# Kernel tuning notes

Measured on AMD Instinct MI355X. Metric: run time of the kernel, lower is better.

Reference implementation:

```python
import math
import jax
import jax.numpy as jnp
from jax import lax


D_MODEL = 2048
BATCH = 16
SEQ = 2048
DEPTH = 4

GRID_W = 64
CTX_LEN = 256
HEAD_DIM = 64
N_BRANCH = 4
MIX_W = D_MODEL // N_BRANCH
NA_HEADS = MIX_W // HEAD_DIM
NA_ROWS = 8
NA_COLS = 16
DIFF_HEADS = MIX_W // (2 * HEAD_DIM)
DIFF_V_DIM = 2 * HEAD_DIM
SWA_HEADS = MIX_W // HEAD_DIM
SWA_KV_HEADS = 2
SWA_GROUP = SWA_HEADS // SWA_KV_HEADS
SWA_WINDOW = 128
POOL_WINDOWS = (2, 4, 8, 16)
POOL_GROUP_W = MIX_W // len(POOL_WINDOWS)
D_FF = -(-(8 * D_MODEL) // (3 * 256)) * 256
Q_BLOCK = 128
ROPE_BASE = 10000.0
NORM_EPS = 1e-6
MASK_VALUE = -1e30
ATTN_SCALE = HEAD_DIM ** -0.5
PROJ_SIZES = (MIX_W, MIX_W, MIX_W, MIX_W, MIX_W, MIX_W, MIX_W, SWA_KV_HEADS * HEAD_DIM, SWA_KV_HEADS * HEAD_DIM, MIX_W, N_BRANCH * D_MODEL)
PROJ_W = sum(PROJ_SIZES)


def rmsnorm(x, g):
    xf = x.astype(jnp.float32)
    y = xf * lax.rsqrt(jnp.mean(xf * xf, axis=-1, keepdims=True) + NORM_EPS)
    return (y * g.astype(jnp.float32)).astype(x.dtype)


def modulate(x, shift, scale):
    return x * (1 + scale) + shift


def split_heads(t, shape):
    return t.reshape(t.shape[:-1] + shape)


def split_cols(t):
    offsets = []
    acc = 0
    for s in PROJ_SIZES[:-1]:
        acc += s
        offsets.append(acc)
    return jnp.split(t, offsets, axis=-1)


def rope_tables(seq):
    t = jnp.arange(seq)
    pos = jnp.stack([t // GRID_W, t % GRID_W], axis=-1).astype(jnp.float32)
    n_freq = HEAD_DIM // 4
    inv = ROPE_BASE ** (-jnp.arange(n_freq, dtype=jnp.float32) / n_freq)
    ang = pos[:, :, None] * inv
    return jnp.cos(ang), jnp.sin(ang)


def rope2d(x, cos, sin):
    n_mid = x.ndim - 3
    cs_shape = (cos.shape[0],) + (1,) * n_mid + cos.shape[1:]
    cos = cos.reshape(cs_shape).astype(x.dtype)
    sin = sin.reshape(cs_shape).astype(x.dtype)
    xs = x.reshape(x.shape[:-1] + (2, 2, HEAD_DIM // 4))
    x0, x1 = xs[..., 0, :], xs[..., 1, :]
    out = jnp.stack([x0 * cos - x1 * sin, x1 * cos + x0 * sin], axis=-2)
    return out.reshape(x.shape)


def neighbourhood_attention(q, k, v, kc, vc, rpb):
    B_, S, H, dh = q.shape
    rows = S // GRID_W
    kr = min(NA_ROWS, rows)
    r = jnp.arange(rows)
    row_idx = jnp.clip(r - kr // 2, 0, rows - kr)[:, None] + jnp.arange(kr)[None, :]
    dr = row_idx - r[:, None] + (NA_ROWS - 1)
    col = jnp.arange(GRID_W)
    col_start = jnp.clip(col - NA_COLS // 2, 0, GRID_W - NA_COLS)
    col_mask = (col[None, :] >= col_start[:, None]) & (col[None, :] < col_start[:, None] + NA_COLS)
    dc = jnp.clip(col[None, :] - col[:, None], -(NA_COLS - 1), NA_COLS - 1) + (NA_COLS - 1)
    bias = rpb[:, dr[:, None, :, None], dc[None, :, None, :]]
    qg = q.reshape(B_, rows, GRID_W, H, dh)
    kg = k.reshape(B_, rows, GRID_W, H, dh)[:, row_idx]
    vg = v.reshape(B_, rows, GRID_W, H, dh)[:, row_idx]
    s = jnp.einsum('brqhd,brkwhd->bhrqkw', qg, kg).astype(jnp.float32) * ATTN_SCALE + bias[None].astype(jnp.float32)
    s = jnp.where(col_mask[:, None, :], s, MASK_VALUE)
    n_lat = kr * GRID_W
    s = s.reshape(B_, H, rows, GRID_W, n_lat)
    sc = jnp.einsum('brqhd,bchd->bhrqc', qg, kc).astype(jnp.float32) * ATTN_SCALE
    p = jax.nn.softmax(jnp.concatenate([s, sc], axis=-1), axis=-1).astype(v.dtype)
    p_lat = p[..., :n_lat].reshape(B_, H, rows, GRID_W, kr, GRID_W)
    o = jnp.einsum('bhrqkw,brkwhd->brqhd', p_lat, vg) + jnp.einsum('bhrqc,bchd->brqhd', p[..., n_lat:], vc)
    return o.reshape(B_, S, H * dh)


def diff_attention_latent(q, k, v, kc, vc, lam):
    B_, S = q.shape[:2]
    nb = S // Q_BLOCK
    qb = jnp.moveaxis(q.reshape((B_, nb, Q_BLOCK) + q.shape[2:]), 1, 0)

    def block(qblk):
        s = jnp.einsum('bqhid,bkhid->bhiqk', qblk, k)
        sc = jnp.einsum('bqhid,bchid->bhiqc', qblk, kc)
        p = jax.nn.softmax(jnp.concatenate([s, sc], axis=-1).astype(jnp.float32) * ATTN_SCALE, axis=-1)
        a = (p[:, :, 0] - lam * p[:, :, 1]).astype(v.dtype)
        return jnp.einsum('bhqk,bkhe->bqhe', a[..., :S], v) + jnp.einsum('bhqc,bche->bqhe', a[..., S:], vc)

    o = lax.map(block, qb)
    return jnp.moveaxis(o, 0, 1).reshape((B_, S) + v.shape[2:])


def diff_attention_ctx(q, k, v, lam):
    s = jnp.einsum('bqhid,bkhid->bhiqk', q, k).astype(jnp.float32) * ATTN_SCALE
    p = jax.nn.softmax(s, axis=-1)
    a = (p[:, :, 0] - lam * p[:, :, 1]).astype(v.dtype)
    return jnp.einsum('bhqk,bkhe->bqhe', a, v)


def diff_output(o, g, lam_init):
    return (rmsnorm(o, g) * (1.0 - lam_init)).reshape(o.shape[:2] + (-1,))


def window_attention(q, k, v, kc, vc, sink):
    B_, S = q.shape[:2]
    W = SWA_WINDOW
    nb = S // W

    def bands(t):
        tp = jnp.pad(t, ((0, 0), (W, W), (0, 0), (0, 0))).reshape((B_, nb + 2, W) + t.shape[2:])
        return jnp.concatenate([tp[:, :-2], tp[:, 1:-1], tp[:, 2:]], axis=2)

    kb, vb = bands(k), bands(v)
    qb = q.reshape((B_, nb, W) + q.shape[2:])
    i = jnp.arange(W)
    j = jnp.arange(3 * W)
    n = jnp.arange(nb)
    rel = j[None, :] - W - i[:, None]
    kpos = n[:, None] * W - W + j[None, :]
    valid = (jnp.abs(rel) <= W)[None] & ((kpos >= 0) & (kpos < S))[:, None, :]
    s = jnp.einsum('bnqkgd,bnjkd->bnkgqj', qb, kb).astype(jnp.float32) * ATTN_SCALE
    s = jnp.where(valid[None, :, None, None], s, MASK_VALUE)
    sc = jnp.einsum('bnqkgd,bckd->bnkgqc', qb, kc).astype(jnp.float32) * ATTN_SCALE
    snk = jnp.broadcast_to(sink.astype(jnp.float32)[None, None, :, :, None, None], s.shape[:-1] + (1,))
    p = jax.nn.softmax(jnp.concatenate([s, sc, snk], axis=-1), axis=-1).astype(v.dtype)
    n_lat = 3 * W
    n_ctx = kc.shape[1]
    o = jnp.einsum('bnkgqj,bnjkd->bnqkgd', p[..., :n_lat], vb) + jnp.einsum('bnkgqc,bckd->bnqkgd', p[..., n_lat:n_lat + n_ctx], vc)
    return o.reshape(B_, S, -1)


def ctx_attention(q, k, v, sink=None):
    B_, L = q.shape[:2]
    s = jnp.einsum('bqkgd,bckd->bkgqc', q, k).astype(jnp.float32) * ATTN_SCALE
    if sink is not None:
        snk = jnp.broadcast_to(sink.astype(jnp.float32)[None, :, :, None, None], s.shape[:-1] + (1,))
        s = jnp.concatenate([s, snk], axis=-1)
    p = jax.nn.softmax(s, axis=-1)[..., :L].astype(v.dtype)
    o = jnp.einsum('bkgqc,bckd->bqkgd', p, v)
    return o.reshape(B_, L, -1)


def pool_mixer(u, w_grp, scale):
    B_, T, _ = u.shape
    ug = u.reshape(B_, T, len(POOL_WINDOWS), POOL_GROUP_W).astype(jnp.float32)
    cs = jnp.concatenate([jnp.zeros_like(ug[:, :1]), jnp.cumsum(ug, axis=1)], axis=1)
    t = jnp.arange(T)
    means = []
    for g, w in enumerate(POOL_WINDOWS):
        lo = jnp.clip(t - w // 2, 0, T)
        hi = jnp.clip(t - w // 2 + w, 0, T)
        cnt = (hi - lo).astype(jnp.float32)[None, :, None]
        means.append((cs[:, hi, g] - cs[:, lo, g]) / cnt)
    pooled = jnp.stack(means, axis=2)
    d = (pooled - ug).astype(u.dtype)
    mixed = jnp.einsum('btgc,gce->btge', d, w_grp)
    return mixed.reshape(B_, T, MIX_W) * scale


def merge_branches(outs, gate_logits, w_br, w_o):
    B_, T = gate_logits.shape[:2]
    gates = jax.nn.sigmoid(gate_logits).reshape(B_, T, N_BRANCH, D_MODEL)
    acc = gates[:, :, 0] * (outs[0] @ w_br[0])
    for n in range(1, N_BRANCH):
        acc = acc + gates[:, :, n] * (outs[n] @ w_br[n])
    return acc @ w_o


def swiglu(h, wg, wu, wd):
    return (jax.nn.silu(h @ wg) * (h @ wu)) @ wd


def setup_inputs(seed: int = 0) -> dict:
    key = jax.random.key(seed)
    ks = jax.random.split(key, 32)
    f32 = jnp.float32
    L = DEPTH
    D = D_MODEL

    def nrm(k, shape, scale):
        return jax.random.normal(k, shape, f32) * scale

    return {
        'x': nrm(ks[0], (BATCH, SEQ, D), 1.0),
        'c': nrm(ks[1], (BATCH, D), 1.0),
        'ctx': nrm(ks[2], (BATCH, CTX_LEN, D), 1.0),
        'c_ctx': nrm(ks[3], (D,), 1.0),
        'w_ada': nrm(ks[4], (L, D, 6 * D), 0.5 * D ** -0.5),
        'b_ada': nrm(ks[5], (L, 6 * D), 0.02),
        'norm_mix': 1.0 + nrm(ks[6], (L, D), 0.02),
        'norm_ffn': 1.0 + nrm(ks[7], (L, D), 0.02),
        'w_in': nrm(ks[8], (L, D, PROJ_W), D ** -0.5),
        'a_q_norm': 1.0 + nrm(ks[9], (L, HEAD_DIM), 0.02),
        'a_k_norm': 1.0 + nrm(ks[10], (L, HEAD_DIM), 0.02),
        'a_rpb': nrm(ks[11], (L, NA_HEADS, 2 * NA_ROWS - 1, 2 * NA_COLS - 1), 0.1),
        'b_q_norm': 1.0 + nrm(ks[12], (L, HEAD_DIM), 0.02),
        'b_k_norm': 1.0 + nrm(ks[13], (L, HEAD_DIM), 0.02),
        'b_lam_q1': nrm(ks[14], (L, HEAD_DIM), 0.1),
        'b_lam_k1': nrm(ks[15], (L, HEAD_DIM), 0.1),
        'b_lam_q2': nrm(ks[16], (L, HEAD_DIM), 0.1),
        'b_lam_k2': nrm(ks[17], (L, HEAD_DIM), 0.1),
        'b_subln': 1.0 + nrm(ks[18], (L, DIFF_V_DIM), 0.02),
        'c_q_norm': 1.0 + nrm(ks[19], (L, HEAD_DIM), 0.02),
        'c_k_norm': 1.0 + nrm(ks[20], (L, HEAD_DIM), 0.02),
        'c_sink': nrm(ks[21], (L, SWA_HEADS), 0.5),
        'd_w': nrm(ks[22], (L, len(POOL_WINDOWS), POOL_GROUP_W, POOL_GROUP_W), POOL_GROUP_W ** -0.5),
        'd_scale': 1.0 + nrm(ks[23], (L, MIX_W), 0.1),
        'w_branch': nrm(ks[24], (L, N_BRANCH, MIX_W, D), MIX_W ** -0.5),
        'w_out': nrm(ks[25], (L, D, D), D ** -0.5),
        'w_ffn_gate': nrm(ks[26], (L, D, D_FF), D ** -0.5),
        'w_ffn_up': nrm(ks[27], (L, D, D_FF), D ** -0.5),
        'w_ffn_down': nrm(ks[28], (L, D_FF, D), D_FF ** -0.5),
    }

# ... rest of the reference not shown
```

## Files before the change

kernel.hip:

```cpp
#ifndef HOST_EMU
#include <hip/hip_runtime.h>
#endif
#include <cstdio>
#include <cstdint>
#include <cmath>
#include <cstring>

#ifndef CFG_D
#define CFG_D 2048
#endif
#ifndef CFG_B
#define CFG_B 16
#endif
#ifndef CFG_S
#define CFG_S 2048
#endif
#ifndef CFG_L
#define CFG_L 4
#endif
#ifndef CFG_CL
#define CFG_CL 256
#endif
constexpr int D = CFG_D, NB = CFG_B, S = CFG_S, NL = CFG_L, CL = CFG_CL;
constexpr int GW = 64, HDIM = 64, MIXW = D / 4, NAH = MIXW / 64, DFH = MIXW / 128, SWH = MIXW / 64, SKV = 2, SG = SWH / SKV;
// ... 939 lines not shown
    const float sk = sink[hq] * L2E, mnew = fmaxf(m, sk), corr = __builtin_amdgcn_exp2f(m - mnew);
    lt = lt * corr + __builtin_amdgcn_exp2f(sk - mnew);
    at_store<64>(O + (size_t)mq * D + 2 * MIXW + 64 * hq, Oa, corr / lt, hh);
}
template <bool CTXQ>
__device__ __forceinline__ void attn_na_unit(LAS unsigned char* lds, const bf16* QKV, const bf16* VT, bf16* O, int b, int head, int rg, const float* rpb, const float* qgain, const F2* RT, int tid, int wave, int lane) {
    asm volatile("" : "+v"(tid), "+v"(lane));
    int koff, voff; at_lane_offsets<64>(lane, koff, voff);
    const int r = lane & 31, hh = lane >> 5, qg = wave & 1, gr = 4 * rg + (wave >> 1);
    const int qc = 32 * qg + r;
    const int mq = (CTXQ ? M_LAT + b * CL : b * S) + gr * GW + qc;
    bf16x8 Qf[4]; at_loadq(Qf, QKV + (size_t)mq * NQKV + C_AQ + 64 * head + 8 * hh, qgain, false, 0, RT, hh);
    f32x16 Oa[2];
#pragma unroll
    for (int bb = 0; bb < 2; ++bb)
#pragma unroll
        for (int i = 0; i < 16; ++i) Oa[bb][i] = 0.f;
    float m = 0.f, l = 0.f; f32x16 negm;
#pragma unroll
    for (int i = 0; i < 16; ++i) negm[i] = 0.f;
    int klo = 0, nlat = 0, rsw = 0;
    if (!CTXQ) { klo = 4 * rg - NAR / 2; klo = klo < 0 ? 0 : (klo > ROWS - NAR ? ROWS - NAR : klo); int kl3 = 4 * rg + 3 - NAR / 2; kl3 = kl3 < 0 ? 0 : (kl3 > ROWS - NAR ? ROWS - NAR : kl3); nlat = kl3 + NAR - klo;
        rsw = gr - NAR / 2; rsw = rsw < 0 ? 0 : (rsw > ROWS - NAR ? ROWS - NAR : rsw); }
    const int NT = nlat + CL / 64;
    const int kcol = C_AK + 64 * head, vcol = C_AV + 64 * head;
    StageRegs<1, 64> R;
    constexpr int NA_TBL = 73728, NA_TROW = 132;
    static_assert(2 * AT_STAGE <= NA_TBL && NA_TBL + (2 * NAR - 1) * NA_TROW * 4 <= RING_BYTES, "NA bias table");
    __syncthreads();
    if (!CTXQ) for (int i = tid; i < (2 * NAR - 1) * (2 * NAC - 1); i += NTHR) { const int dr_ = i / (2 * NAC - 1), ix_ = i - dr_ * (2 * NAC - 1);
        *(LAS float*)(lds + NA_TBL + (dr_ * NA_TROW + 48 + ix_) * 4) = rpb[head * (2 * NAR - 1) * (2 * NAC - 1) + i] * L2E; }
    const int btl = NA_TBL + (15 + 4 * hh - qc + 48) * 4;
    at_load<1, 64>(R, QKV, nlat > 0 ? b * S + klo * GW : M_LAT + b * CL, kcol, vcol, tid);
    at_write<1, 64>(lds, R, tid);
    __syncthreads();
    for (int j = 0; j < NT; ++j) {
        if (j + 1 < NT) { const int jn = j + 1; at_load<1, 64>(R, QKV, jn < nlat ? b * S + (klo + jn) * GW : M_LAT + b * CL + 64 * (jn - nlat), kcol, vcol, tid); }
        const int kr = klo + j; const bool lat = j < nlat;
        if (!lat || (kr >= rsw && kr < rsw + NAR))
            at_compute<64, 1>(lds + (j & 1) * AT_STAGE, 0, Qf, Oa, m, l, negm, lane, koff, voff, lat, qc, (int)(size_t)lds + btl + (kr - gr + NAR - 1) * NA_TROW * 4, nullptr);
        if (j + 1 < NT) at_write<1, 64>(lds + ((j + 1) & 1) * AT_STAGE, R, tid);
        __syncthreads();
    }
    const float lt = l + __shfl_xor(l, 32);
    at_store<64>(O + (size_t)mq * D + 64 * head, Oa, 1.0f / lt, hh);
}
__device__ __forceinline__ void vt_items4(LAS unsigned char* lds, const bf16* QKV, bf16* VT, int it0, int nit, int tid) {
    constexpr int NCT = NVC / 64;
    const int tok = tid >> 3, c8 = tid & 7;
    v4u v[4];
#pragma unroll
    for (int q = 0; q < 4; ++q) { const int it = it0 + q; v[q] = (v4u){0u, 0u, 0u, 0u};
        if (it < nit) { const int tt = it / NCT, ct = it % NCT; const int scol = ct < MIXW / 64 ? C_AV + 64 * ct : (ct < 2 * MIXW / 64 ? C_BV + 64 * (ct - MIXW / 64) : C_SV + 64 * (ct - 2 * MIXW / 64));
            v[q] = *(const v4u*)(QKV + (size_t)(tt * 64 + tok) * NQKV + scol + 8 * c8); } }
    __syncthreads();
#pragma unroll
    for (int q = 0; q < 4; ++q) { LAS unsigned short* T = (LAS unsigned short*)(lds + q * 9216) + (tok ^ (8 * c8));
        T[(8 * c8 + 0) * 72] = (unsigned short)(v[q].x & 0xffffu); T[(8 * c8 + 1) * 72] = (unsigned short)(v[q].x >> 16);
        T[(8 * c8 + 2) * 72] = (unsigned short)(v[q].y & 0xffffu); T[(8 * c8 + 3) * 72] = (unsigned short)(v[q].y >> 16);
        T[(8 * c8 + 4) * 72] = (unsigned short)(v[q].z & 0xffffu); T[(8 * c8 + 5) * 72] = (unsigned short)(v[q].z >> 16);
        T[(8 * c8 + 6) * 72] = (unsigned short)(v[q].w & 0xffffu); T[(8 * c8 + 7) * 72] = (unsigned short)(v[q].w >> 16); }
    __syncthreads();
    const int ch = tid >> 3, c = tid & 7;
#pragma unroll
    for (int q = 0; q < 4; ++q) { const int it = it0 + q;
        if (it < nit) { const int tt = it / NCT, ct = it % NCT;
            const v4u o = *(const LAS v4u*)(lds + q * 9216 + ch * 144 + ((c ^ (ch >> 3)) * 16));
            *(v4u*)(VT + (size_t)(ct * 64 + ch) * MT + tt * 64 + 8 * c) = o; } }
}
__device__ __forceinline__ void prep_geom(int gi, int& col0, int& ns) {
    if (gi == 0) { col0 = C_AQ; ns = NAH; } else if (gi == 1) { col0 = C_AK; ns = NAH; } else if (gi == 2) { col0 = C_BQ; ns = 2 * DFH; }
    else if (gi == 3) { col0 = C_BK; ns = 2 * DFH; } else if (gi == 4) { col0 = C_SQ; ns = SWH; } else { col0 = C_SK; ns = SKV; }
}
__device__ __forceinline__ v4u prep_load(const bf16* QKV, int m, int gi, int lane) {
    int col0, ns; prep_geom(gi, col0, ns);
    const int sl = lane >> 3, part = lane & 7;
    v4u v = (v4u){0u, 0u, 0u, 0u}; if (sl < ns) v = *(const v4u*)(QKV + (size_t)m * NQKV + col0 + 64 * sl + 8 * part);
    return v;
}
__device__ __forceinline__ void prep_finish(bf16* QKV, v4u v, int m, int gi, const LayerP& P, const F2* RT, int lane) {
    int col0, ns; prep_geom(gi, col0, ns);
    const float* g = gi == 0 ? P.aqn : gi == 1 ? P.akn : gi == 2 ? P.bqn : gi == 3 ? P.bkn : gi == 4 ? P.cqn : P.ckn;
    const bool isq = (gi == 0 || gi == 2 || gi == 4), rope = gi >= 2;
    const int sl = lane >> 3, part = lane & 7; const bool act = sl < ns;
    bool isctx; int b, t; row_decode(m, isctx, b, t);
    bf16* p = QKV + (size_t)m * NQKV + col0 + 64 * sl + 8 * part;
    float x[8] = {bflo(v.x), bfhi(v.x), bflo(v.y), bfhi(v.y), bflo(v.z), bfhi(v.z), bflo(v.w), bfhi(v.w)};
    float ss = 0.f;
#pragma unroll
    for (int i = 0; i < 8; ++i) ss += x[i] * x[i];
    ss += __shfl_xor(ss, 1); ss += __shfl_xor(ss, 2); ss += __shfl_xor(ss, 4);
    const float r = 1.0f / sqrtf(ss * (1.f / 64.f) + NORM_EPS);
    const f32x4 g0 = *(const f32x4*)(g + 8 * part), g1 = *(const f32x4*)(g + 8 * part + 4);
    x[0] *= r * g0.x; x[1] *= r * g0.y; x[2] *= r * g0.z; x[3] *= r * g0.w; x[4] *= r * g1.x; x[5] *= r * g1.y; x[6] *= r * g1.z; x[7] *= r * g1.w;
    if (rope && !isctx) {
        const int pos = (part >> 2) ? t % GW : t / GW; const bool hi = (part & 2) != 0; const int fb = 8 * (part & 1);
#pragma unroll
        for (int i = 0; i < 8; ++i) { const float o = __shfl_xor(x[i], 2); const F2 cs = RT[pos * 16 + fb + i]; x[i] = hi ? x[i] * cs.x + o * cs.y : x[i] * cs.x - o * cs.y; }
    }
    const float sc = isq ? 0.125f : 1.0f;
    v4u w; w.x = pk2(x[0] * sc, x[1] * sc); w.y = pk2(x[2] * sc, x[3] * sc); w.z = pk2(x[4] * sc, x[5] * sc); w.w = pk2(x[6] * sc, x[7] * sc);
    if (act) *(v4u*)p = w;
}
template <int W>
__device__ __forceinline__ void pool_d_w(const bf16* QKV, bf16* OUT, int ldo, int m, int c8) {
    bool isctx; int b, t; row_decode(m, isctx, b, t);
    const int T = isctx ? CL : S, ch = c8 * 8, lo = t - W / 2;
    const bf16* base = QKV + (size_t)(m - t) * NQKV + C_DU + ch;
    v4u v[W];
#pragma unroll
    for (int j = 0; j < W; ++j) { int jj = lo + j; jj = jj < 0 ? 0 : (jj > T - 1 ? T - 1 : jj); v[j] = *(const v4u*)(base + (size_t)jj * NQKV); }
    float sum[8] = {0.f, 0.f, 0.f, 0.f, 0.f, 0.f, 0.f, 0.f}; int cnt = 0;
#pragma unroll
    for (int j = 0; j < W; ++j) { const int jj = lo + j; const bool ok = jj >= 0 && jj < T; const float f = ok ? 1.0f : 0.0f; cnt += ok ? 1 : 0;
        sum[0] += f * bflo(v[j].x); sum[1] += f * bfhi(v[j].x); sum[2] += f * bflo(v[j].y); sum[3] += f * bfhi(v[j].y); sum[4] += f * bflo(v[j].z); sum[5] += f * bfhi(v[j].z); sum[6] += f * bflo(v[j].w); sum[7] += f * bfhi(v[j].w); }
    const float inv = 1.0f / (float)cnt; const v4u u = v[W / 2];
    v4u o; o.x = pk2(sum[0] * inv - bflo(u.x), sum[1] * inv - bfhi(u.x)); o.y = pk2(sum[2] * inv - bflo(u.y), sum[3] * inv - bfhi(u.y));
    o.z = pk2(sum[4] * inv - bflo(u.z), sum[5] * inv - bfhi(u.z)); o.w = pk2(sum[6] * inv - bflo(u.w), sum[7] * inv - bfhi(u.w));
    *(v4u*)(OUT + (size_t)m * ldo + ch) = o;
}
__device__ __forceinline__ int launder_i(int i) { asm volatile("" : "+s"(i)); return i; }
struct Args { const float* in[29]; float* out; unsigned char* ws; int ph_lo, ph_hi; };
static_assert(sizeof(Args) == 29 * 8 + 8 + 8 + 8, "Args has no padding");

enum { I_X = 0, I_C, I_CTX, I_CCTX, I_WADA, I_BADA, I_NMIX, I_NFFN, I_WIN, I_AQN, I_AKN, I_RPB, I_BQN, I_BKN, I_LQ1, I_LK1, I_LQ2, I_LK2, I_SUBLN, I_CQN, I_CKN, I_SINK, I_DW, I_DSCALE, I_WBR, I_WOUT, I_WG, I_WU, I_WD };
constexpr int NPRO = 2, NPL = 9, NPHASE = NPRO + NL * NPL;

__global__ void __launch_bounds__(NTHR, 2) mega(Args args) {
    extern __shared__ __attribute__((aligned(16))) unsigned char lds_raw[];
    LAS unsigned char* lds = (LAS unsigned char*)lds_raw;
    const int tid = threadIdx.x, lane0 = tid & 63, wave = __builtin_amdgcn_readfirstlane(tid >> 6);
    const int G = gridDim.x, bx = blockIdx.x;
    const int gw = bx * NWAVES + wave, NGW = G * NWAVES;
    const long gt0 = (long)bx * NTHR + tid, NGT = (long)G * NTHR;
    unsigned char* ws = args.ws;
    unsigned* ctl = (unsigned*)(ws + WS_CTL);
    float* CACT = (float*)(ws + WS_MISC + MISC_CACT); F2* RT = (F2*)(ws + WS_MISC + MISC_RT); float* LAM = (float*)(ws + WS_MISC + MISC_LAM); float* KG = (float*)(ws + WS_MISC + MISC_LAM + 64);
    float* MODV = (float*)(ws + WS_MODV); float* CTXR = (float*)(ws + WS_CTXR);
    bf16* WIN_T = (bf16*)(ws + WS_WIN);
    bf16* H = (bf16*)(ws + WS_H); float* OB = (float*)(ws + WS_H); bf16* QKV = (bf16*)(ws + WS_QKV); bf16* ACC = (bf16*)(ws + WS_QKV);
    unsigned char* GATES = ws + WS_GATES; bf16* HID = (bf16*)(ws + WS_GATES); bf16* DPOOL = (bf16*)(ws + WS_DPOOL); bf16* O = (bf16*)(ws + WS_O);
    u32x4* TMP = (u32x4*)(ws + WS_TMP) + (size_t)bx * (256 * 256 / 8); bf16* VT = (bf16*)(ws + WS_VT);
    bf16* XB = (bf16*)(ws + WS_XB); float* PB = (float*)(ws + WS_CTXR);

    for (int u = tid; u < (LDS_BYTES - LDSCTL_OFF) / 4; u += NTHR) ((LAS unsigned*)(lds + LDSCTL_OFF))[u] = 0u;
    __syncthreads();
    const int lo = args.ph_lo, hi = args.ph_hi;
    XcdBarrier bar; bar.bar = ctl + CW_BAR; bar.x = 0; bar.st = nullptr;
    if (hi - lo > 1) bar = xcd_barrier_post(ctl + CW_BAR, (volatile LAS unsigned*)(lds + MISC_OFF) + 8);
#define IN(k) (lo <= (k) && (k) < hi)
#define AIN(i) (args.in[launder_i(i)])
#define SEAM(k) do { if (IN(k) && IN((k) + 1)) xcd_barrier(bar); } while (0)

    constexpr int I_IN = (D / 64) * (PROJW / 32), I_BR = (MIXW / 64) * (D / 32), I_OUT = (D / 64) * (D / 32), I_GU = (D / 64) * (DFF / 32), I_DN = (DFF / 64) * (D / 32);
    constexpr int NIT = I_IN + 3 * I_BR + I_OUT + 2 * I_GU + I_DN;
#define CONV_ITEM(it_, LL, WBRp, WOUTp, WGUp, WDp) do { int r = (it_); \
            if (r < I_IN) { const int nb = PROJW / 32, kb = r / nb, n0 = (r % nb) * 32; transpose_item(AIN(I_WIN) + (size_t)(LL) * D * PROJW, PROJW, WIN_T, D, kb * 64, n0, kperm_row(n0), scr, lane); break; } r -= I_IN; \
            if (r < 3 * I_BR) { const int n = r / I_BR, rr = r % I_BR, nb = D / 32, kb = rr / nb, n0 = (rr % nb) * 32; \
                transpose_item(AIN(I_WBR) + ((size_t)(LL) * 4 + n) * MIXW * D, D, (WBRp) + (size_t)n * D * MIXW, MIXW, kb * 64, n0, n0, scr, lane); break; } r -= 3 * I_BR; \
            if (r < I_OUT) { const int nb = D / 32, kb = r / nb, n0 = (r % nb) * 32; transpose_item(AIN(I_WOUT) + (size_t)(LL) * D * D, D, (WOUTp), D, kb * 64, n0, n0, scr, lane); break; } r -= I_OUT; \
            if (r < 2 * I_GU) { const int up = r / I_GU, rr = r % I_GU, nb = DFF / 32, kb = rr / nb, n0 = (rr % nb) * 32; \
                transpose_item(AIN(up ? I_WU : I_WG) + (size_t)(LL) * D * DFF, DFF, (WGUp), D, kb * 64, n0, (n0 / 128) * 256 + (n0 % 128) + up * 128, scr, lane); break; } r -= 2 * I_GU; \
            { const int nb = D / 32, kb = r / nb, n0 = (r % nb) * 32; transpose_item(AIN(I_WD) + (size_t)(LL) * DFF * D, D, (WDp), DFF, kb * 64, n0, n0, scr, lane); } } while (0)
    constexpr int XPRE = 8192;
    static_assert(XPRE % (64 * 8) == 0 && XPRE < NIT, "pre-conversion share");
    constexpr int KS = 8, KSL = D / KS, NCB = 6 * D / 256;
    float* PART = (float*)(ws + WS_GATES);
    if (IN(0)) { long gt = gt0; asm volatile("" : "+v"(gt));
        for (long i = gt; i < 64 * 16; i += NGT) { const int pos = (int)(i / 16), f = (int)(i % 16); const float inv = powf(10000.0f, -(float)f / 16.0f); const float a = (float)pos * inv; F2 cs; cs.x = cosf(a); cs.y = sinf(a); RT[i] = cs; }
        for (long i = gt; i < NL * 64; i += NGT) { const int l_ = (int)(i / 64), e_ = (int)(i % 64); KG[l_ * 192 + e_] = AIN(I_AKN)[i]; KG[l_ * 192 + 64 + e_] = AIN(I_BKN)[i]; KG[l_ * 192 + 128 + e_] = AIN(I_CKN)[i]; }
        if (gt < NL) { const int l = (int)gt; float s1 = 0.f, s2 = 0.f;
            for (int i = 0; i < HDIM; ++i) { s1 += AIN(I_LQ1)[l * HDIM + i] * AIN(I_LK1)[l * HDIM + i]; s2 += AIN(I_LQ2)[l * HDIM + i] * AIN(I_LK2)[l * HDIM + i]; }
            const float li = 0.8f - 0.6f * expf(-0.3f * (float)l); LAM[2 * l] = expf(s1) - expf(s2) + li; LAM[2 * l + 1] = li; }
        int lane = lane0; asm volatile("" : "+v"(lane));
        static_assert(NCB % NWAVES == 0, "the 8 wave tasks of a workgroup share (layer, K slice)");
        LAS float* st = (LAS float*)lds;
        for (int t0 = bx * NWAVES; t0 < NL * KS * NCB; t0 += NGW) {
            const int cb = (t0 + wave) % NCB, ks = (t0 / NCB) % KS, l = t0 / (NCB * KS);
            __syncthreads();
            for (int i = tid; i < (NB + 1) * KSL; i += NTHR) { const int r = i / KSL, k = i - r * KSL; const float cv = r < NB ? AIN(I_C)[r * D + ks * KSL + k] : AIN(I_CCTX)[ks * KSL + k]; st[i] = cv / (1.0f + __expf(-cv)); }
            __syncthreads();
            const float* w = AIN(I_WADA) + ((size_t)l * D + (size_t)ks * KSL) * 6 * D + cb * 256 + 4 * lane;
            f32x4 a[NB + 1];
#pragma unroll
            for (int r = 0; r <= NB; ++r) a[r] = (f32x4){0.f, 0.f, 0.f, 0.f};
            f32x4 w0[4], w1[4];
#pragma unroll
            for (int i = 0; i < 4; ++i) w0[i] = *(const f32x4*)(w + (size_t)i * 6 * D);
#define ADA_ROWS(wv, kk) do { f32x4 ca = *(const LAS f32x4*)(st + (kk)); \
                _Pragma("unroll") for (int r = 0; r <= NB; ++r) { f32x4 na = ca; if (r < NB) na = *(const LAS f32x4*)(st + (r + 1) * KSL + (kk)); \
                    a[r] += wv[0] * ca.x; a[r] += wv[1] * ca.y; a[r] += wv[2] * ca.z; a[r] += wv[3] * ca.w; \
                    __builtin_amdgcn_sched_barrier(0); ca = na; } } while (0)
#pragma unroll 1
            for (int k = 0; k < KSL; k += 8) {
#pragma unroll
                for (int i = 0; i < 4; ++i) w1[i] = *(const f32x4*)(w + (size_t)(k + 4 + i) * 6 * D);
                ADA_ROWS(w0, k);
                if (k + 8 < KSL) {
#pragma unroll
                    for (int i = 0; i < 4; ++i) w0[i] = *(const f32x4*)(w + (size_t)(k + 8 + i) * 6 * D); }
                ADA_ROWS(w1, k + 4);
            }
#undef ADA_ROWS
#pragma unroll
            for (int r = 0; r <= NB; ++r) *(f32x4*)(PART + (((size_t)l * KS + ks) * (NB + 1) + r) * 6 * D + cb * 256 + 4 * lane) = a[r];
        }
    }
    if (IN(0) && bx >= 192) {
        int lane = lane0; asm volatile("" : "+v"(lane));
        LAS float* scr = (LAS float*)(lds + wave * 16384);
        for (int it = (bx - 192) * NWAVES + wave; it < XPRE; it += 64 * NWAVES)
            CONV_ITEM(it, 0, (bf16*)(ws + WS_WBR), (bf16*)(ws + WS_WOUT), (bf16*)(ws + WS_WGU), (bf16*)(ws + WS_WD));
    }
    SEAM(0);
    if (IN(1)) { long gt = gt0; asm volatile("" : "+v"(gt));
        for (long i = gt; i < (long)NL * (NB + 1) * (6 * D / 4); i += NGT) { const int j4 = (int)(i % (6 * D / 4)), r = (int)((i / (6 * D / 4)) % (NB + 1)), l = (int)(i / ((long)(6 * D / 4) * (NB + 1)));
            f32x4 s = *(const f32x4*)(AIN(I_BADA) + (size_t)l * 6 * D + 4 * j4);
#pragma unroll
            for (int ks = 0; ks < KS; ++ks) s += *(const f32x4*)(PART + (((size_t)l * KS + ks) * (NB + 1) + r) * 6 * D + 4 * j4);
            *(f32x4*)(MODV + ((size_t)l * (NB + 1) + r) * 6 * D + 4 * j4) = s; }
    }
    SEAM(1);
    for (int l = 0; l < NL; ++l) {
        const int pb = NPRO + l * NPL; const bool lastl = (l == NL - 1);
        const float* modl = MODV + (size_t)l * (NB + 1) * 6 * D;
#define XSRC() (l == 0 ? AIN(I_X) : (const float*)args.out)
#define CSRC() (l == 0 ? AIN(I_CTX) : (const float*)CTXR)

#define WOFS_ ((l & 1) ? (WS_W2 - WS_WBR) : (size_t)0)
#define WOFN_ ((l & 1) ? (size_t)0 : (WS_W2 - WS_WBR))
#define WBR_T ((bf16*)(ws + WS_WBR + WOFS_))
#define WOUT_T ((bf16*)(ws + WS_WOUT + WOFS_))
#define WGU_T ((bf16*)(ws + WS_WGU + WOFS_))
#define WD_T ((bf16*)(ws + WS_WD + WOFS_))
#define WBR_N ((bf16*)(ws + WS_WBR + WOFN_))
#define WOUT_N ((bf16*)(ws + WS_WOUT + WOFN_))
#define WGU_N ((bf16*)(ws + WS_WGU + WOFN_))
#define WD_N ((bf16*)(ws + WS_WD + WOFN_))
#define POOL_FOLD(LL, WBRp) do { \
            for (int task = gw; task < (MIXW / 8) * (D / 64); task += NGW) { \
                const int kc8 = task % (MIXW / 8), db = task / (MIXW / 8), k0 = kc8 * 8, g = k0 / PGW, c0 = k0 % PGW, d = db * 64 + lane; \
                const float* dw = AIN(I_DW) + (size_t)(LL) * 4 * PGW * PGW + ((size_t)g * PGW + c0) * PGW; \
                const float* dsc = AIN(I_DSCALE) + (LL) * MIXW + g * PGW; \
                const float* wb = AIN(I_WBR) + ((size_t)(LL) * 4 + 3) * MIXW * D + (size_t)(g * PGW) * D + d; \
                float a[8]; \
                _Pragma("unroll") for (int i = 0; i < 8; ++i) a[i] = 0.f; \
                _Pragma("unroll 1") for (int e0 = 0; e0 < PGW; e0 += 16) { float wv[16];                         \
                    _Pragma("unroll") for (int e = 0; e < 16; ++e) wv[e] = wb[(size_t)(e0 + e) * D]; \
                    _Pragma("unroll") for (int e = 0; e < 16; ++e) { const float ws_ = wv[e] * dsc[e0 + e]; \
                        _Pragma("unroll") for (int i = 0; i < 8; ++i) a[i] += dw[i * PGW + e0 + e] * ws_; } } \
                v4u o; o.x = pk2(a[0], a[1]); o.y = pk2(a[2], a[3]); o.z = pk2(a[4], a[5]); o.w = pk2(a[6], a[7]); \
                *(v4u*)((WBRp) + (size_t)3 * D * MIXW + (size_t)d * MIXW + k0) = o; } } while (0)

        if (IN(pb + 0) && l == 0) {
            int lane = lane0; asm volatile("" : "+v"(lane));
            LAS float* scr = (LAS float*)(lds + wave * 16384);
            for (int it = XPRE + gw; it < NIT; it += NGW) CONV_ITEM(it, 0, WBR_T, WOUT_T, WGU_T, WD_T);
            POOL_FOLD(0, WBR_T);
        }
#define NORM_PHASE_F(nrows, gainp, CH_SH, CH_SC, srcl, srcc) do { int lane = lane0; asm volatile("" : "+v"(lane)); \
            for (int m = gw; m < (nrows); m += NGW) { const bool isc = m >= M_LAT; \
                const float* xr = isc ? (srcc) + (size_t)(m - M_LAT) * D : (srcl) + (size_t)m * D; \
                const float* mr = modl + (size_t)(isc ? NB : m / S) * 6 * D; \
                f32x4 v[D / 256]; float ss = 0.f; \
                _Pragma("unroll") for (int j = 0; j < D / 256; ++j) { v[j] = *(const f32x4*)(xr + 4 * lane + 256 * j); ss += (v[j].x * v[j].x + v[j].y * v[j].y) + (v[j].z * v[j].z + v[j].w * v[j].w); } \
                const float rs = 1.0f / sqrtf(wave_sum(ss) * (1.0f / D) + NORM_EPS); \
                _Pragma("unroll") for (int j = 0; j < D / 256; ++j) { const int c = 4 * lane + 256 * j; \
                    const f32x4 gn = *(const f32x4*)((gainp) + c), sh = *(const f32x4*)(mr + (CH_SH) * D + c), sc = *(const f32x4*)(mr + (CH_SC) * D + c); \
                    const f32x4 y = (v[j] * rs * gn) * (sc + 1.0f) + sh; \
                    unsigned long long o = (unsigned long long)pk2(y.x, y.y) | ((unsigned long long)pk2(y.z, y.w) << 32); \
                    *(unsigned long long*)(H + (size_t)m * D + c) = o; \
                    unsigned long long xo = (unsigned long long)pk2(v[j].x, v[j].y) | ((unsigned long long)pk2(v[j].z, v[j].w) << 32); \
                    *(unsigned long long*)(XB + (size_t)m * D + c) = xo; } } } while (0)
#define NORM_UNP(u, x0, x1) do { x0.x = bflo(u.x); x0.y = bfhi(u.x); x0.z = bflo(u.y); x0.w = bfhi(u.y); x1.x = bflo(u.z); x1.y = bfhi(u.z); x1.z = bflo(u.w); x1.w = bfhi(u.w); } while (0)
#define NORM_PHASE_B(nrows, gainp, CH_SH, CH_SC) do { int lane = lane0; asm volatile("" : "+v"(lane)); \
            for (int p = gw; p < (nrows) / 2; p += NGW) { const int m = 2 * p; const bool isc = m >= M_LAT;        \
                const bf16* xr = XB + (size_t)m * D; \
                const float* mr = modl + (size_t)(isc ? NB : m / S) * 6 * D; \
                u32x4 v[2][D / 512]; float ss0 = 0.f, ss1 = 0.f; \
                _Pragma("unroll") for (int j = 0; j < D / 512; ++j) { v[0][j] = *(const u32x4*)(xr + 8 * lane + 512 * j); v[1][j] = *(const u32x4*)(xr + D + 8 * lane + 512 * j); } \
                if (isc) { const float* pr = PB + (size_t)(m - M_LAT) * D + 8 * lane;        \
                    _Pragma("unroll") for (int j = 0; j < D / 512; ++j) _Pragma("unroll") for (int r_ = 0; r_ < 2; ++r_) { \
                        const f32x4 p0 = *(const f32x4*)(pr + (size_t)r_ * D + 512 * j), p1 = *(const f32x4*)(pr + (size_t)r_ * D + 512 * j + 4); \
                        f32x4 x0, x1; NORM_UNP(v[r_][j], x0, x1); x0 += p0; x1 += p1; \
                        u32x4 o; o.x = pk2(x0.x, x0.y); o.y = pk2(x0.z, x0.w); o.z = pk2(x1.x, x1.y); o.w = pk2(x1.z, x1.w); v[r_][j] = o; \
                        *(u32x4*)(XB + (size_t)(m + r_) * D + 8 * lane + 512 * j) = o; } } \
                _Pragma("unroll") for (int j = 0; j < D / 512; ++j) { f32x4 x0, x1; NORM_UNP(v[0][j], x0, x1); \
                    ss0 += ((x0.x * x0.x + x0.y * x0.y) + (x0.z * x0.z + x0.w * x0.w)) + ((x1.x * x1.x + x1.y * x1.y) + (x1.z * x1.z + x1.w * x1.w)); \
                    NORM_UNP(v[1][j], x0, x1); \
                    ss1 += ((x0.x * x0.x + x0.y * x0.y) + (x0.z * x0.z + x0.w * x0.w)) + ((x1.x * x1.x + x1.y * x1.y) + (x1.z * x1.z + x1.w * x1.w)); } \
                const float rs0 = 1.0f / sqrtf(wave_sum(ss0) * (1.0f / D) + NORM_EPS), rs1 = 1.0f / sqrtf(wave_sum(ss1) * (1.0f / D) + NORM_EPS); \
                _Pragma("unroll") for (int j = 0; j < D / 512; ++j) { const int c = 8 * lane + 512 * j; \
                    const f32x4 gn0 = *(const f32x4*)((gainp) + c), sh0 = *(const f32x4*)(mr + (CH_SH) * D + c), sc0 = *(const f32x4*)(mr + (CH_SC) * D + c); \
                    const f32x4 gn1 = *(const f32x4*)((gainp) + c + 4), sh1 = *(const f32x4*)(mr + (CH_SH) * D + c + 4), sc1 = *(const f32x4*)(mr + (CH_SC) * D + c + 4); \
                    const f32x4 m0 = gn0 * (sc0 + 1.0f), m1 = gn1 * (sc1 + 1.0f); \
                    f32x4 x0, x1; NORM_UNP(v[0][j], x0, x1); \
                    f32x4 y0 = (x0 * rs0) * m0 + sh0, y1 = (x1 * rs0) * m1 + sh1; \
                    u32x4 o; o.x = pk2(y0.x, y0.y); o.y = pk2(y0.z, y0.w); o.z = pk2(y1.x, y1.y); o.w = pk2(y1.z, y1.w); \
                    *(u32x4*)(H + (size_t)m * D + c) = o; \
                    NORM_UNP(v[1][j], x0, x1); \
                    y0 = (x0 * rs1) * m0 + sh0; y1 = (x1 * rs1) * m1 + sh1; \
                    o.x = pk2(y0.x, y0.y); o.y = pk2(y0.z, y0.w); o.z = pk2(y1.x, y1.y); o.w = pk2(y1.z, y1.w); \
                    *(u32x4*)(H + (size_t)(m + 1) * D + c) = o; } } } while (0)
        if (IN(pb + 0)) { if (l == 0) { const float* xs_ = AIN(I_X); const float* cs_ = AIN(I_CTX); NORM_PHASE_F(MT, AIN(I_NMIX) + (size_t)l * D, 0, 1, xs_, cs_); }
                          else NORM_PHASE_B(MT, AIN(I_NMIX) + (size_t)l * D, 0, 1); }
        SEAM(pb + 0);

        if (IN(pb + 1)) {
            pg8::Gemm g{H, WIN_T, D, D, D};
            pg8::Sched Sd{M_LAT / 256, PROJW / 256, M_CTX / 256, lastl ? NQKV / 256 : PROJW / 256, 1, G, bx, 0, 0, 0, 0};
            EpiWin E{QKV, GATES, KG + l * 192, RT};
            pg8::gemm_phase<EpiWin>(lds, g, Sd, E);
        }
        SEAM(pb + 1);

#define MAKE_P() LayerP P; P.aqn = AIN(I_AQN) + l * HDIM; P.akn = AIN(I_AKN) + l * HDIM; P.rpb = AIN(I_RPB) + (size_t)l * NAH * (2 * NAR - 1) * (2 * NAC - 1); \
        P.bqn = AIN(I_BQN) + l * HDIM; P.bkn = AIN(I_BKN) + l * HDIM; P.subln = AIN(I_SUBLN) + l * 128; P.cqn = AIN(I_CQN) + l * HDIM; P.ckn = AIN(I_CKN) + l * HDIM; \
        P.sink = AIN(I_SINK) + l * SWH; P.dw = AIN(I_DW) + (size_t)l * 4 * PGW * PGW; P.dscale = AIN(I_DSCALE) + l * MIXW

        if (IN(pb + 3)) {
            MAKE_P();
            int tidl = tid; asm volatile("" : "+v"(tidl));
#define lanel (tidl & 63)
            const float lam = LAM[2 * l], lami = LAM[2 * l + 1];
            constexpr int U_DIFF = NB * DFH * (S / 128), U_NA = NB * NAH * (ROWS / 4), U_SWA = NB * SKV * (S / 64);
            constexpr int U_DIFFC = NB * DFH * (CL / 128), U_NAC = NB * NAH * (CL / 256), U_SWAC = NB * SKV * (CL / 64);
            static_assert(U_DIFF % 8 == 0 && U_NA % 8 == 0 && U_SWA % 8 == 0 && U_DIFFC % 8 == 0 && U_NAC % 8 == 0 && U_SWAC % 8 == 0, "unit counts");
            const int utot = U_DIFF + U_NA + U_SWA + (lastl ? 0 : U_DIFFC + U_NAC + U_SWAC);
            #define XREM(v, n) (((v) % 8) * ((n) / 8) + (v) / 8)
            for (int u = bx; u < U_DIFF; u += G) { int v = u; if (v < U_DIFF) { v = XREM(v, U_DIFF); const int qb = v % (S / 128), h = (v / (S / 128)) % DFH, b = v / ((S / 128) * DFH); attn_diff_unit<false>(lds, QKV, VT, O, b, h, qb, lam, lami, P.subln, P.bqn, RT, tidl, wave, lanel); continue; } v -= U_DIFF; }
            if (!lastl) for (int u = bx; u < U_DIFFC; u += G) { int v = u; if (v < U_DIFFC) { v = XREM(v, U_DIFFC); const int qb = v % (CL / 128), h = (v / (CL / 128)) % DFH, b = v / ((CL / 128) * DFH); attn_diff_unit<true>(lds, QKV, VT, O, b, h, qb, lam, lami, P.subln, P.bqn, RT, tidl, wave, lanel); continue; } v -= U_DIFFC; }
#define CONV_STEPS(uc_) ((uc_) < 8 ? 2 * (uc_) : (uc_) + 8)
            const int utot2 = U_NA + U_SWA + (lastl ? 0 : U_NAC + U_SWAC);
            for (int u = bx; u < utot2; u += G) {
                if (!lastl) {
                    const int uc = (u - bx) / G; int cit = gw + CONV_STEPS(uc) * NGW; const int cend = gw + CONV_STEPS(uc + 1) * NGW;
                    if (cit < NIT) {
                        int lane = lanel; LAS float* scr = (LAS float*)(lds + wave * 16384);
                        __syncthreads();
                        for (; cit < cend && cit < NIT; cit += NGW) CONV_ITEM(cit, l + 1, WBR_N, WOUT_N, WGU_N, WD_N);
                    }
                }
                int v = u;
                if (v < U_NA) { v = XREM(v, U_NA); const int rg = v % (ROWS / 4), hd = (v / (ROWS / 4)) % NAH, b = v / ((ROWS / 4) * NAH); attn_na_unit<false>(lds, QKV, VT, O, b, hd, rg, P.rpb, P.aqn, RT, tidl, wave, lanel); continue; } v -= U_NA;
                if (v < U_SWA) { v = XREM(v, U_SWA); const int qb = v % (S / 64), kvh = (v / (S / 64)) % SKV, b = v / ((S / 64) * SKV); attn_swa_unit<false>(lds, QKV, VT, O, b, kvh, qb, P.sink, P.cqn, RT, tidl, wave, lanel); continue; } v -= U_SWA;
                if (v < U_NAC) { v = XREM(v, U_NAC); const int rg = v % (CL / 256), hd = (v / (CL / 256)) % NAH, b = v / ((CL / 256) * NAH); attn_na_unit<true>(lds, QKV, VT, O, b, hd, rg, P.rpb, P.aqn, RT, tidl, wave, lanel); continue; } v -= U_NAC;
                { v = XREM(v, U_SWAC); const int qb = v % (CL / 64), kvh = (v / (CL / 64)) % SKV, b = v / ((CL / 64) * SKV); attn_swa_unit<true>(lds, QKV, VT, O, b, kvh, qb, P.sink, P.cqn, RT, tidl, wave, lanel); }
            }
            if (!lastl) {
                int lane = lanel; LAS float* scr = (LAS float*)(lds + wave * 16384);
                __syncthreads();
                static_assert(CONV_STEPS((U_NA + U_SWA + U_NAC + U_SWAC) / 256) * 2048 >= NIT, "every workgroup's in-loop conversion steps cover all items (256 workgroups x 8 waves)");
                POOL_FOLD(l + 1, WBR_N);
            }
            {
                const int pm_rows = lastl ? M_LAT : MT; long gt = gt0; asm volatile("" : "+v"(gt));
                for (long i = gt; i < (long)pm_rows * 16; i += NGT) { const int m = (int)(i >> 4), cl = (int)(i & 15);
                    pool_d_w<2>(QKV, O + 3 * MIXW, D, m, cl); pool_d_w<4>(QKV, O + 3 * MIXW, D, m, 16 + cl); pool_d_w<8>(QKV, O + 3 * MIXW, D, m, 32 + cl); pool_d_w<16>(QKV, O + 3 * MIXW, D, m, 48 + cl); } }
        }
#undef lanel
        SEAM(pb + 3);

        if (IN(pb + 4)) {
            pg8::merge_phase(lds, O, WBR_T, GATES, ACC, lastl ? M_LAT / 256 : MT / 256, G, bx);
        }
        SEAM(pb + 4);

        if (IN(pb + 5)) {
            pg8::Gemm g{ACC, WOUT_T, D, D, D};
            pg8::Sched Sd{M_LAT / 256, D / 256, lastl ? 0 : M_CTX / 256, D / 256, 1, G, bx, (size_t)(D / 2), D / 2, 0, 1};
            EpiResid E{XB, nullptr, PB, modl, 2};
            pg8::gemm_phase<EpiResid>(lds, g, Sd, E);
        }
        SEAM(pb + 5);

        if (IN(pb + 6)) { const int nr = lastl ? M_LAT : MT; NORM_PHASE_B(nr, AIN(I_NFFN) + (size_t)l * D, 3, 4); }
        SEAM(pb + 6);

        if (IN(pb + 7)) {
            pg8::Gemm g{H, WGU_T, D, D, D};
            pg8::Sched Sd{M_LAT / 256, 2 * DFF / 256, lastl ? 0 : M_CTX / 256, 2 * DFF / 256, 1, G, bx, 0, 0, 0, 0};
            EpiFfnUp E{HID};
            pg8::gemm_phase<EpiFfnUp>(lds, g, Sd, E);
        }
        SEAM(pb + 7);

        if (IN(pb + 8)) {
            pg8::Gemm g{HID, WD_T, DFF, DFF, DFF};
            pg8::Sched Sd{M_LAT / 256, D / 256, lastl ? 0 : M_CTX / 256, D / 256, 1, G, bx, (size_t)(DFF / 2), DFF / 2, 1, 1};
            EpiResid E{XB, lastl ? args.out : nullptr, PB, modl, 5};
            pg8::gemm_phase<EpiResid>(lds, g, Sd, E);
        }
        SEAM(pb + 8);
    }
#undef IN
#undef SEAM
#undef AIN
#undef XSRC
#undef CSRC
#undef NORM_PHASE_F
#undef CONV_ITEM
#undef WOFS_
#undef WOFN_
#undef WBR_T
#undef WOUT_T
#undef WGU_T
#undef WD_T
#undef WBR_N
#undef WOUT_N
#undef WGU_N
#undef WD_N
#undef CONV_STEPS
#undef POOL_FOLD
#undef NORM_PHASE_B
#undef NORM_UNP
#undef MAKE_P
}

#ifndef MK_PER_PHASE
#define MK_PER_PHASE 0
#endif
extern "C" void kernel_launch(void* const* d_in, const int* in_sizes, int n_in, void* d_out, int out_size, void* d_ws, size_t ws_size, hipStream_t stream) {
    static int grid = 0;
    if (grid == 0) {
        if (n_in != 29 || out_size != M_LAT * D || ws_size < WS_END) { fprintf(stderr, "kernel_launch: unexpected shapes (n_in %d out %d ws %zu need %zu)\n", n_in, out_size, ws_size, (size_t)WS_END); grid = -1; return; }
        int dev = 0, cus = 0, per_cu = 0;
// ... 20 lines not shown
```

Baseline: 19.25 ms.

## Drop prologue weight pre-conversion and process two rows per wave in forward norm

Removes the early share of layer-0 weight transposition that ran on spare workgroups during the adaLN-modulation phase, so all conversion now happens in the layer-0 prologue phase. The forward RMSNorm-modulate phase now handles two rows per wave, loading both rows up front and reusing the gain and modulation vectors across them. The first change moves conversion work off the overlapped phase, which may lengthen the critical path. The second aims to improve memory-level parallelism and cut redundant gain/shift/scale loads, at the cost of more registers.

```diff
diff --git a/kernel.hip b/kernel.hip
--- a/kernel.hip
+++ b/kernel.hip
@@ -1115,18 +1115,6 @@
 #define AIN(i) (args.in[launder_i(i)])
 #define SEAM(k) do { if (IN(k) && IN((k) + 1)) xcd_barrier(bar); } while (0)
 
-    constexpr int I_IN = (D / 64) * (PROJW / 32), I_BR = (MIXW / 64) * (D / 32), I_OUT = (D / 64) * (D / 32), I_GU = (D / 64) * (DFF / 32), I_DN = (DFF / 64) * (D / 32);
-    constexpr int NIT = I_IN + 3 * I_BR + I_OUT + 2 * I_GU + I_DN;
-#define CONV_ITEM(it_, LL, WBRp, WOUTp, WGUp, WDp) do { int r = (it_); \
-            if (r < I_IN) { const int nb = PROJW / 32, kb = r / nb, n0 = (r % nb) * 32; transpose_item(AIN(I_WIN) + (size_t)(LL) * D * PROJW, PROJW, WIN_T, D, kb * 64, n0, kperm_row(n0), scr, lane); break; } r -= I_IN; \
-            if (r < 3 * I_BR) { const int n = r / I_BR, rr = r % I_BR, nb = D / 32, kb = rr / nb, n0 = (rr % nb) * 32; \
-                transpose_item(AIN(I_WBR) + ((size_t)(LL) * 4 + n) * MIXW * D, D, (WBRp) + (size_t)n * D * MIXW, MIXW, kb * 64, n0, n0, scr, lane); break; } r -= 3 * I_BR; \
-            if (r < I_OUT) { const int nb = D / 32, kb = r / nb, n0 = (r % nb) * 32; transpose_item(AIN(I_WOUT) + (size_t)(LL) * D * D, D, (WOUTp), D, kb * 64, n0, n0, scr, lane); break; } r -= I_OUT; \
-            if (r < 2 * I_GU) { const int up = r / I_GU, rr = r % I_GU, nb = DFF / 32, kb = rr / nb, n0 = (rr % nb) * 32; \
-                transpose_item(AIN(up ? I_WU : I_WG) + (size_t)(LL) * D * DFF, DFF, (WGUp), D, kb * 64, n0, (n0 / 128) * 256 + (n0 % 128) + up * 128, scr, lane); break; } r -= 2 * I_GU; \
-            { const int nb = D / 32, kb = r / nb, n0 = (r % nb) * 32; transpose_item(AIN(I_WD) + (size_t)(LL) * DFF * D, D, (WDp), DFF, kb * 64, n0, n0, scr, lane); } } while (0)
-    constexpr int XPRE = 8192;
-    static_assert(XPRE % (64 * 8) == 0 && XPRE < NIT, "pre-conversion share");
     constexpr int KS = 8, KSL = D / KS, NCB = 6 * D / 256;
     float* PART = (float*)(ws + WS_GATES);
     if (IN(0)) { long gt = gt0; asm volatile("" : "+v"(gt));
@@ -1169,12 +1157,6 @@
             for (int r = 0; r <= NB; ++r) *(f32x4*)(PART + (((size_t)l * KS + ks) * (NB + 1) + r) * 6 * D + cb * 256 + 4 * lane) = a[r];
         }
     }
-    if (IN(0) && bx >= 192) {
-        int lane = lane0; asm volatile("" : "+v"(lane));
-        LAS float* scr = (LAS float*)(lds + wave * 16384);
-        for (int it = (bx - 192) * NWAVES + wave; it < XPRE; it += 64 * NWAVES)
-            CONV_ITEM(it, 0, (bf16*)(ws + WS_WBR), (bf16*)(ws + WS_WOUT), (bf16*)(ws + WS_WGU), (bf16*)(ws + WS_WD));
-    }
     SEAM(0);
     if (IN(1)) { long gt = gt0; asm volatile("" : "+v"(gt));
         for (long i = gt; i < (long)NL * (NB + 1) * (6 * D / 4); i += NGT) { const int j4 = (int)(i % (6 * D / 4)), r = (int)((i / (6 * D / 4)) % (NB + 1)), l = (int)(i / ((long)(6 * D / 4) * (NB + 1)));
@@ -1200,6 +1182,16 @@
 #define WOUT_N ((bf16*)(ws + WS_WOUT + WOFN_))
 #define WGU_N ((bf16*)(ws + WS_WGU + WOFN_))
 #define WD_N ((bf16*)(ws + WS_WD + WOFN_))
+        constexpr int I_IN = (D / 64) * (PROJW / 32), I_BR = (MIXW / 64) * (D / 32), I_OUT = (D / 64) * (D / 32), I_GU = (D / 64) * (DFF / 32), I_DN = (DFF / 64) * (D / 32);
+        constexpr int NIT = I_IN + 3 * I_BR + I_OUT + 2 * I_GU + I_DN;
+#define CONV_ITEM(it_, LL, WBRp, WOUTp, WGUp, WDp) do { int r = (it_); \
+            if (r < I_IN) { const int nb = PROJW / 32, kb = r / nb, n0 = (r % nb) * 32; transpose_item(AIN(I_WIN) + (size_t)(LL) * D * PROJW, PROJW, WIN_T, D, kb * 64, n0, kperm_row(n0), scr, lane); break; } r -= I_IN; \
+            if (r < 3 * I_BR) { const int n = r / I_BR, rr = r % I_BR, nb = D / 32, kb = rr / nb, n0 = (rr % nb) * 32; \
+                transpose_item(AIN(I_WBR) + ((size_t)(LL) * 4 + n) * MIXW * D, D, (WBRp) + (size_t)n * D * MIXW, MIXW, kb * 64, n0, n0, scr, lane); break; } r -= 3 * I_BR; \
+            if (r < I_OUT) { const int nb = D / 32, kb = r / nb, n0 = (r % nb) * 32; transpose_item(AIN(I_WOUT) + (size_t)(LL) * D * D, D, (WOUTp), D, kb * 64, n0, n0, scr, lane); break; } r -= I_OUT; \
+            if (r < 2 * I_GU) { const int up = r / I_GU, rr = r % I_GU, nb = DFF / 32, kb = rr / nb, n0 = (rr % nb) * 32; \
+                transpose_item(AIN(up ? I_WU : I_WG) + (size_t)(LL) * D * DFF, DFF, (WGUp), D, kb * 64, n0, (n0 / 128) * 256 + (n0 % 128) + up * 128, scr, lane); break; } r -= 2 * I_GU; \
+            { const int nb = D / 32, kb = r / nb, n0 = (r % nb) * 32; transpose_item(AIN(I_WD) + (size_t)(LL) * DFF * D, D, (WDp), DFF, kb * 64, n0, n0, scr, lane); } } while (0)
 #define POOL_FOLD(LL, WBRp) do { \
             for (int task = gw; task < (MIXW / 8) * (D / 64); task += NGW) { \
                 const int kc8 = task % (MIXW / 8), db = task / (MIXW / 8), k0 = kc8 * 8, g = k0 / PGW, c0 = k0 % PGW, d = db * 64 + lane; \
@@ -1218,23 +1210,31 @@
         if (IN(pb + 0) && l == 0) {
             int lane = lane0; asm volatile("" : "+v"(lane));
             LAS float* scr = (LAS float*)(lds + wave * 16384);
-            for (int it = XPRE + gw; it < NIT; it += NGW) CONV_ITEM(it, 0, WBR_T, WOUT_T, WGU_T, WD_T);
+            for (int it = gw; it < NIT; it += NGW) CONV_ITEM(it, 0, WBR_T, WOUT_T, WGU_T, WD_T);
             POOL_FOLD(0, WBR_T);
         }
 #define NORM_PHASE_F(nrows, gainp, CH_SH, CH_SC, srcl, srcc) do { int lane = lane0; asm volatile("" : "+v"(lane)); \
-            for (int m = gw; m < (nrows); m += NGW) { const bool isc = m >= M_LAT; \
+            for (int p = gw; p < (nrows) / 2; p += NGW) { const int m = 2 * p; const bool isc = m >= M_LAT;        \
                 const float* xr = isc ? (srcc) + (size_t)(m - M_LAT) * D : (srcl) + (size_t)m * D; \
                 const float* mr = modl + (size_t)(isc ? NB : m / S) * 6 * D; \
-                f32x4 v[D / 256]; float ss = 0.f; \
-                _Pragma("unroll") for (int j = 0; j < D / 256; ++j) { v[j] = *(const f32x4*)(xr + 4 * lane + 256 * j); ss += (v[j].x * v[j].x + v[j].y * v[j].y) + (v[j].z * v[j].z + v[j].w * v[j].w); } \
-                const float rs = 1.0f / sqrtf(wave_sum(ss) * (1.0f / D) + NORM_EPS); \
+                f32x4 v[2][D / 256]; float ss0 = 0.f, ss1 = 0.f; \
+                _Pragma("unroll") for (int j = 0; j < D / 256; ++j) { v[0][j] = *(const f32x4*)(xr + 4 * lane + 256 * j); v[1][j] = *(const f32x4*)(xr + D + 4 * lane + 256 * j); } \
+                _Pragma("unroll") for (int j = 0; j < D / 256; ++j) { ss0 += (v[0][j].x * v[0][j].x + v[0][j].y * v[0][j].y) + (v[0][j].z * v[0][j].z + v[0][j].w * v[0][j].w); \
+                    ss1 += (v[1][j].x * v[1][j].x + v[1][j].y * v[1][j].y) + (v[1][j].z * v[1][j].z + v[1][j].w * v[1][j].w); } \
+                const float rs0 = 1.0f / sqrtf(wave_sum(ss0) * (1.0f / D) + NORM_EPS), rs1 = 1.0f / sqrtf(wave_sum(ss1) * (1.0f / D) + NORM_EPS); \
                 _Pragma("unroll") for (int j = 0; j < D / 256; ++j) { const int c = 4 * lane + 256 * j; \
                     const f32x4 gn = *(const f32x4*)((gainp) + c), sh = *(const f32x4*)(mr + (CH_SH) * D + c), sc = *(const f32x4*)(mr + (CH_SC) * D + c); \
-                    const f32x4 y = (v[j] * rs * gn) * (sc + 1.0f) + sh; \
+                    const f32x4 mg = gn * (sc + 1.0f); \
+                    f32x4 y = (v[0][j] * rs0) * mg + sh; \
                     unsigned long long o = (unsigned long long)pk2(y.x, y.y) | ((unsigned long long)pk2(y.z, y.w) << 32); \
                     *(unsigned long long*)(H + (size_t)m * D + c) = o; \
-                    unsigned long long xo = (unsigned long long)pk2(v[j].x, v[j].y) | ((unsigned long long)pk2(v[j].z, v[j].w) << 32); \
-                    *(unsigned long long*)(XB + (size_t)m * D + c) = xo; } } } while (0)
+                    y = (v[1][j] * rs1) * mg + sh; \
+                    o = (unsigned long long)pk2(y.x, y.y) | ((unsigned long long)pk2(y.z, y.w) << 32); \
+                    *(unsigned long long*)(H + (size_t)(m + 1) * D + c) = o; \
+                    unsigned long long xo = (unsigned long long)pk2(v[0][j].x, v[0][j].y) | ((unsigned long long)pk2(v[0][j].z, v[0][j].w) << 32); \
+                    *(unsigned long long*)(XB + (size_t)m * D + c) = xo; \
+                    xo = (unsigned long long)pk2(v[1][j].x, v[1][j].y) | ((unsigned long long)pk2(v[1][j].z, v[1][j].w) << 32); \
+                    *(unsigned long long*)(XB + (size_t)(m + 1) * D + c) = xo; } } } while (0)
 #define NORM_UNP(u, x0, x1) do { x0.x = bflo(u.x); x0.y = bfhi(u.x); x0.z = bflo(u.y); x0.w = bfhi(u.y); x1.x = bflo(u.z); x1.y = bfhi(u.z); x1.z = bflo(u.w); x1.w = bfhi(u.w); } while (0)
 #define NORM_PHASE_B(nrows, gainp, CH_SH, CH_SC) do { int lane = lane0; asm volatile("" : "+v"(lane)); \
             for (int p = gw; p < (nrows) / 2; p += NGW) { const int m = 2 * p; const bool isc = m >= M_LAT;        \
```

Result: no change. 19.20 ms (-0.2%).
